# Performance work log

Hardware: AMD Instinct MI355X
Metric: run time of the kernel (lower is better)

The kernel has to match this reference:

```python
"""One inference step (1 layer) of a hybrid decoder: parallel short gated convolution + mLSTM
matrix memory branches merged by per-channel sigmoid gates, then a squared-ReLU MLP, with
DeepNorm post-LayerNorm residuals. One set of weights serves two request groups.

Inputs:
  x_prompt    (BATCH, SEQ, D_MODEL)        new sequences, positions 0..SEQ-1
  x_sample    (DEC_BATCH, DEC_SEQ, D_MODEL) new tokens at positions PAST_LEN..PAST_LEN+DEC_SEQ-1
  state_conv  (DEPTH, DEC_BATCH, CONV_W-1, D_CONV)    last 2 rows of the conv input C*(W_h x)
  state_C     (DEPTH, DEC_BATCH, N_HEADS, D_HEAD, D_HEAD) stabilised mLSTM matrix memory (k x v)
  state_n     (DEPTH, DEC_BATCH, N_HEADS, D_HEAD)     stabilised mLSTM normaliser vector
  state_m     (DEPTH, DEC_BATCH, N_HEADS)             mLSTM running-max stabiliser
  weights with leading DEPTH axis (see setup_inputs).
Output tuple:
  (y_prompt (BATCH,SEQ,D_MODEL), y_sample (DEC_BATCH,DEC_SEQ,D_MODEL),
   conv_prompt (DEPTH,BATCH,CONV_W-1,D_CONV), conv_sample (DEPTH,DEC_BATCH,CONV_W-1,D_CONV),
   C_prompt (DEPTH,BATCH,N_HEADS,D_HEAD,D_HEAD), C_sample (DEPTH,DEC_BATCH,N_HEADS,D_HEAD,D_HEAD),
   n_prompt (DEPTH,BATCH,N_HEADS,D_HEAD), n_sample (DEPTH,DEC_BATCH,N_HEADS,D_HEAD),
   m_prompt (DEPTH,BATCH,N_HEADS), m_sample (DEPTH,DEC_BATCH,N_HEADS))
"""
import jax, jax.numpy as jnp
from jax import lax

D_MODEL = 1024
BATCH = 8
SEQ = 2048
DEPTH = 1
DEC_BATCH = 128
DEC_SEQ = 4

D_CONV = D_MODEL
CONV_W = 3
N_HEADS = 4
D_HEAD = D_MODEL // N_HEADS
D_MLSTM = N_HEADS * D_HEAD
D_FF = 4 * D_MODEL
CHUNK = 128
LN_EPS = 1e-5
ALPHA = (2.0 * DEPTH) ** 0.25
BETA = (8.0 * DEPTH) ** -0.25
F_BIAS_LO = 3.0
F_BIAS_HI = 6.0
D_IN = 3 * D_CONV + 4 * D_MLSTM + 2 * N_HEADS + 2 * D_MODEL


def _split_points():
    sizes = (D_CONV, D_CONV, D_CONV, D_MLSTM, D_MLSTM, D_MLSTM, D_MLSTM,
             N_HEADS, N_HEADS, D_MODEL, D_MODEL)
    pts, acc = [], 0
    for s in sizes[:-1]:
        acc += s
        pts.append(acc)
    return pts


def layer_norm(x, g, b):
    xf = x.astype(jnp.float32)
    mu = jnp.mean(xf, axis=-1, keepdims=True)
    xc = xf - mu
    var = jnp.mean(xc * xc, axis=-1, keepdims=True)
    y = xc * lax.rsqrt(var + LN_EPS) * g.astype(jnp.float32) + b.astype(jnp.float32)
    return y.astype(x.dtype)


def short_conv(u, buf, w):
    """Causal depthwise conv of width CONV_W. u (B,T,Dc), buf (B,CONV_W-1,Dc), w (CONV_W,Dc)."""
    T = u.shape[1]
    up = jnp.concatenate([buf.astype(u.dtype), u], axis=1)
    y = up[:, 0:T] * w[0]
    for j in range(1, CONV_W):
        y = y + up[:, j:j + T] * w[j]
    return y, up[:, -(CONV_W - 1):]


def mlstm_chunkwise(q, k, v, logi, logf, C0, n0, m0, chunk):
    """Exact per-token mLSTM in chunkwise-parallel form with running-max stabiliser.
    q,k,v (B,T,H,D) f32; logi, logf (B,T,H) f32; C0 (B,H,D,D); n0 (B,H,D); m0 (B,H).
    Returns h (B,T,H,D) and final (C, n, m) in stabilised form."""
    Bsz, T, H, D = q.shape
    nc = T // chunk
    L = chunk

    def to_chunks(a):
        return a.reshape(Bsz, nc, L, H, D).transpose(1, 0, 3, 2, 4)

    def g_chunks(a):
        return a.reshape(Bsz, nc, L, H).transpose(1, 0, 3, 2)

    mask = jnp.tril(jnp.ones((L, L), dtype=bool))

    def step(carry, xs):
        C, n, m = carry
        qc, kc, vc, ic, fc = xs
        b = jnp.cumsum(fc, axis=-1)
        inter = b + m[..., None]
        Dm = b[..., :, None] - b[..., None, :] + ic[..., None, :]
        Dm = jnp.where(mask, Dm, -jnp.inf)
        m_t = jnp.maximum(inter, jnp.max(Dm, axis=-1))
        w_inter = jnp.exp(inter - m_t)
        S = jnp.einsum('bhtd,bhsd->bhts', qc, kc) * jnp.exp(Dm - m_t[..., None])
        num = (w_inter[..., None] * jnp.einsum('bhtd,bhdv->bhtv', qc, C)
               + jnp.einsum('bhts,bhsv->bhtv', S, vc))
        den = w_inter * jnp.einsum('bhtd,bhd->bht', qc, n) + jnp.sum(S, axis=-1)
        h = num / jnp.maximum(jnp.abs(den), jnp.exp(-m_t))[..., None]
        m_new = m_t[..., -1]
        decay = jnp.exp(b[..., -1] + m - m_new)
        ws = jnp.exp(ic + b[..., -1:] - b - m_new[..., None])
        C_new = decay[..., None, None] * C + jnp.einsum('bhs,bhsd,bhsv->bhdv', ws, kc, vc)
        n_new = decay[..., None] * n + jnp.einsum('bhs,bhsd->bhd', ws, kc)
        return (C_new, n_new, m_new), h

    (C, n, m), hs = lax.scan(step, (C0, n0, m0),
                             (to_chunks(q), to_chunks(k), to_chunks(v), g_chunks(logi), g_chunks(logf)))
    h = hs.transpose(1, 0, 3, 2, 4).reshape(Bsz, T, H, D)
    return h, C, n, m


def hybrid_layer(x, conv_buf, C0, n0, m0, chunk, w_in, b_gate, conv_w, w_conv_out, mh_g,
                 w_m_out, w_o, ln1_g, ln1_b, w_ff1, w_ff2, ln2_g, ln2_b):
    Bsz, T, _ = x.shape
    f32 = jnp.float32
    z = x @ w_in
    (bg, cg, hc, q, k, v, o, ig, fg, gc, gm) = jnp.split(z, _split_points(), axis=-1)
    conv, new_buf = short_conv(cg * hc, conv_buf, conv_w)
    y_conv = (bg * conv) @ w_conv_out
    qf = q.reshape(Bsz, T, N_HEADS, D_HEAD).astype(f32)
    kf = k.reshape(Bsz, T, N_HEADS, D_HEAD).astype(f32) * (D_HEAD ** -0.5)
    vf = v.reshape(Bsz, T, N_HEADS, D_HEAD).astype(f32)
    bgf = b_gate.astype(f32)
    logi = ig.astype(f32) + bgf[:N_HEADS]
    logf = jax.nn.log_sigmoid(fg.astype(f32) + bgf[N_HEADS:])
    h, C, n, m = mlstm_chunkwise(qf, kf, vf, logi, logf, C0.astype(f32), n0.astype(f32),
                                 m0.astype(f32), chunk)
    mu = jnp.mean(h, axis=-1, keepdims=True)
    hc_ = h - mu
    h = hc_ * lax.rsqrt(jnp.mean(hc_ * hc_, axis=-1, keepdims=True) + LN_EPS)
    h = h.reshape(Bsz, T, D_MLSTM) * mh_g.astype(f32) * jax.nn.sigmoid(o.astype(f32))
    y_m = h.astype(x.dtype) @ w_m_out
    merged = jax.nn.sigmoid(gc) * y_conv + jax.nn.sigmoid(gm) * y_m
    x1 = layer_norm(ALPHA * x + merged @ w_o, ln1_g, ln1_b)
    hid = jnp.square(jax.nn.relu(x1 @ w_ff1))
    x2 = layer_norm(ALPHA * x1 + hid @ w_ff2, ln2_g, ln2_b)
    dt = x.dtype
    return x2, new_buf.astype(dt), C.astype(dt), n.astype(dt), m.astype(dt)


def setup_inputs(seed: int = 0) -> dict:
    key = jax.random.key(seed)
    ks = jax.random.split(key, 24)
    nrm = lambda kk, shape, s: jax.random.normal(kk, shape, jnp.float32) * s
    f_bias = jnp.linspace(F_BIAS_LO, F_BIAS_HI, N_HEADS, dtype=jnp.float32)
    b_gate = jnp.concatenate([
        nrm(ks[9], (DEPTH, N_HEADS), 0.1),
        f_bias[None, :] + nrm(ks[10], (DEPTH, N_HEADS), 0.1)], axis=-1)
    return {
        "x_prompt": nrm(ks[0], (BATCH, SEQ, D_MODEL), 1.0),
        "x_sample": nrm(ks[1], (DEC_BATCH, DEC_SEQ, D_MODEL), 1.0),
        "state_conv": nrm(ks[2], (DEPTH, DEC_BATCH, CONV_W - 1, D_CONV), 1.0),
        "state_C": nrm(ks[3], (DEPTH, DEC_BATCH, N_HEADS, D_HEAD, D_HEAD), 0.1),
        "state_n": nrm(ks[4], (DEPTH, DEC_BATCH, N_HEADS, D_HEAD), 0.1),
        "state_m": 1.0 + nrm(ks[5], (DEPTH, DEC_BATCH, N_HEADS), 0.5),
        "w_in": nrm(ks[6], (DEPTH, D_MODEL, D_IN), D_MODEL ** -0.5),
        "b_gate": b_gate,
        "conv_w": nrm(ks[7], (DEPTH, CONV_W, D_CONV), CONV_W ** -0.5),
        "w_conv_out": nrm(ks[8], (DEPTH, D_CONV, D_MODEL), BETA * D_CONV ** -0.5),
        "mh_g": 1.0 + nrm(ks[11], (DEPTH, D_MLSTM), 0.02),
        "w_m_out": nrm(ks[12], (DEPTH, D_MLSTM, D_MODEL), BETA * D_MLSTM ** -0.5),
        "w_o": nrm(ks[13], (DEPTH, D_MODEL, D_MODEL), BETA * D_MODEL ** -0.5),
        "ln1_g": 1.0 + nrm(ks[14], (DEPTH, D_MODEL), 0.02),
        "ln1_b": nrm(ks[15], (DEPTH, D_MODEL), 0.02),
        "w_ff1": nrm(ks[16], (DEPTH, D_MODEL, D_FF), BETA * D_MODEL ** -0.5),
        "w_ff2": nrm(ks[17], (DEPTH, D_FF, D_MODEL), BETA * D_FF ** -0.5),
        "ln2_g": 1.0 + nrm(ks[18], (DEPTH, D_MODEL), 0.02),
        "ln2_b": nrm(ks[19], (DEPTH, D_MODEL), 0.02),
    }


def reference(x_prompt, x_sample, state_conv, state_C, state_n, state_m, w_in, b_gate, conv_w,
              w_conv_out, mh_g, w_m_out, w_o, ln1_g, ln1_b, w_ff1, w_ff2, ln2_g, ln2_b):
    dt = x_prompt.dtype
    chunk_p = CHUNK if SEQ % CHUNK == 0 else SEQ
    xp, xs = x_prompt, x_sample
    cp_l, cs_l, Cp_l, Cs_l, np_l, ns_l, mp_l, ms_l = [], [], [], [], [], [], [], []
    for l in range(DEPTH):
        params = (w_in[l], b_gate[l], conv_w[l], w_conv_out[l], mh_g[l], w_m_out[l], w_o[l],
                  ln1_g[l], ln1_b[l], w_ff1[l], w_ff2[l], ln2_g[l], ln2_b[l])
        xp, cp, Cp, np_, mp = hybrid_layer(
            xp, jnp.zeros((BATCH, CONV_W - 1, D_CONV), dt),
            jnp.zeros((BATCH, N_HEADS, D_HEAD, D_HEAD), jnp.float32),
            jnp.zeros((BATCH, N_HEADS, D_HEAD), jnp.float32),
            jnp.zeros((BATCH, N_HEADS), jnp.float32), chunk_p, *params)
        xs, cs, Cs, ns, ms = hybrid_layer(
            xs, state_conv[l], state_C[l], state_n[l], state_m[l], DEC_SEQ, *params)
        cp_l.append(cp); cs_l.append(cs); Cp_l.append(Cp); Cs_l.append(Cs)
        np_l.append(np_); ns_l.append(ns); mp_l.append(mp); ms_l.append(ms)
    return (xp, xs, jnp.stack(cp_l), jnp.stack(cs_l), jnp.stack(Cp_l), jnp.stack(Cs_l),
            jnp.stack(np_l), jnp.stack(ns_l), jnp.stack(mp_l), jnp.stack(ms_l))
```

## Files before the change

### kernel.hip

```cpp
#include <hip/hip_runtime.h>
#include <hip/hip_cooperative_groups.h>
#include <cstdio>
namespace cg = cooperative_groups;

#ifndef PHMASK
#define PHMASK 1023
#endif
#ifndef MK_MULTI
#define MK_MULTI 0
#endif

#define LAS __attribute__((address_space(3)))
typedef unsigned short bf16_t;
typedef short bf16x8 __attribute__((ext_vector_type(8)));
typedef float f32x4 __attribute__((ext_vector_type(4)));
typedef float f32x2 __attribute__((ext_vector_type(2)));
typedef unsigned u32x4 __attribute__((ext_vector_type(4)));
typedef unsigned u32x2 __attribute__((ext_vector_type(2)));

constexpr int DM = 1024, NPROMPT = 8 * 2048, NSAMPLE = 128 * 4, NTOK = NPROMPT + NSAMPLE;
constexpr int SEQ = 2048, NH = 4, DH = 256, DFF = 4096, DIN = 9224, NZ = 9216, ZC = 5120;
constexpr float ALPHA = 1.189207115002721f;
constexpr float LN_EPS = 1e-5f;
constexpr int Z_BG = 0, Z_U = 1024, Z_O = 2048, Z_GC = 3072, Z_GM = 4096;
// ... 221 lines not shown
#undef PG8_WAIT_L
#undef PG8_BAR
#undef PG8_SCHED
}
}
using pg8::Unit;

#define EPI_LOOP_BEGIN \
    _Pragma("unroll") for (int ai = 0; ai < 2; ++ai) _Pragma("unroll") for (int m = 0; m < 4; ++m) { const int row = u.pm * 256 + ai * 128 + wr * 64 + m * 16 + fr; \
    _Pragma("unroll") for (int bj = 0; bj < 2; ++bj) { const int lc = bj * 128 + wc * 32 + 8 * fq; const f32x4 v0 = acc[ai][bj][m][0], v1 = acc[ai][bj][m][1];
#define EPI_LOOP_END } }

struct EpiZ {
    bf16_t* Z; bf16_t* QKV; bf16_t* KT;
    __device__ __forceinline__ void operator()(const f32x4 (&acc)[2][2][4][2], const Unit& u, int wr, int wc, int fr, int fq) const {
        const int pn = u.pn;
        if (pn >= 4 && pn < 12) {
#pragma unroll
            for (int ai = 0; ai < 2; ++ai)
#pragma unroll
                for (int m = 0; m < 4; ++m) { const int row = u.pm * 256 + ai * 128 + wr * 64 + m * 16 + fr;
                    const f32x4 a0 = acc[ai][0][m][0] * acc[ai][1][m][0], a1 = acc[ai][0][m][1] * acc[ai][1][m][1];
                    u32x4 w; w.x = cvt_pk_bf16(a0[0], a0[1]); w.y = cvt_pk_bf16(a0[2], a0[3]); w.z = cvt_pk_bf16(a1[0], a1[1]); w.w = cvt_pk_bf16(a1[2], a1[3]);
                    *(u32x4*)(Z + (size_t)row * ZC + Z_U + (pn - 4) * 128 + wc * 32 + 8 * fq) = w; }
            return;
        }
        if (pn >= 12 && pn < 24) {
            const int grp = (pn - 12) >> 2, hh = (pn - 12) & 3;
            bf16_t* dst = QKV + (size_t)grp * NTOK * DM;
            EPI_LOOP_BEGIN
                const size_t rr = row < NPROMPT ? (size_t)((row >> 11) * 4 + hh) * SEQ + (row & 2047) : (size_t)HM_SAMPLE0 + (size_t)(((row - NPROMPT) >> 2) * 4 + hh) * 4 + ((row - NPROMPT) & 3);
                u32x4 w; w.x = cvt_pk_bf16(v0[0], v0[1]); w.y = cvt_pk_bf16(v0[2], v0[3]); w.z = cvt_pk_bf16(v1[0], v1[1]); w.w = cvt_pk_bf16(v1[2], v1[3]);
                *(u32x4*)(dst + rr * 256 + lc) = w;
                if (grp == 1 && row < NPROMPT) {
                    bf16_t* kt = KT + ((size_t)(((row >> 11) * 4 + hh) * 256 + lc)) * SEQ + (row & 2047);
                    kt[0 * SEQ] = (bf16_t)(w.x & 0xffff); kt[1 * SEQ] = (bf16_t)(w.x >> 16); kt[2 * SEQ] = (bf16_t)(w.y & 0xffff); kt[3 * SEQ] = (bf16_t)(w.y >> 16);
                    kt[4 * SEQ] = (bf16_t)(w.z & 0xffff); kt[5 * SEQ] = (bf16_t)(w.z >> 16); kt[6 * SEQ] = (bf16_t)(w.w & 0xffff); kt[7 * SEQ] = (bf16_t)(w.w >> 16);
                }
            EPI_LOOP_END
            return;
        }
        const int zc0 = pn < 4 ? pn * 256 : Z_O + (pn - 24) * 256;
        const bool sg = pn >= 24;
        EPI_LOOP_BEGIN
            f32x4 a0 = v0, a1 = v1;
            if (sg) {
#pragma unroll
                for (int j = 0; j < 4; ++j) { a0[j] = sigmoidf_(a0[j]); a1[j] = sigmoidf_(a1[j]); }
            }
            u32x4 w; w.x = cvt_pk_bf16(a0[0], a0[1]); w.y = cvt_pk_bf16(a0[2], a0[3]); w.z = cvt_pk_bf16(a1[0], a1[1]); w.w = cvt_pk_bf16(a1[2], a1[3]);
            *(u32x4*)(Z + (size_t)row * ZC + zc0 + lc) = w;
        EPI_LOOP_END
    }
};
struct EpiGate {
    bf16_t* O; const bf16_t* T; const bf16_t* Z; int gcol; int add;
    __device__ __forceinline__ void operator()(const f32x4 (&acc)[2][2][4][2], const Unit& u, int wr, int wc, int fr, int fq) const {
        EPI_LOOP_BEGIN
            const int col = u.pn * 256 + lc;
            const u32x4 gw = *(const u32x4*)(Z + (size_t)row * ZC + gcol + col);
            f32x4 a0, a1;
            a0[0] = bf_lo(gw.x) * v0[0]; a0[1] = bf_hi(gw.x) * v0[1]; a0[2] = bf_lo(gw.y) * v0[2]; a0[3] = bf_hi(gw.y) * v0[3];
            a1[0] = bf_lo(gw.z) * v1[0]; a1[1] = bf_hi(gw.z) * v1[1]; a1[2] = bf_lo(gw.w) * v1[2]; a1[3] = bf_hi(gw.w) * v1[3];
            if (add) { const u32x4 tw = *(const u32x4*)(T + (size_t)row * DM + col);
                a0[0] += bf_lo(tw.x); a0[1] += bf_hi(tw.x); a0[2] += bf_lo(tw.y); a0[3] += bf_hi(tw.y); a1[0] += bf_lo(tw.z); a1[1] += bf_hi(tw.z); a1[2] += bf_lo(tw.w); a1[3] += bf_hi(tw.w); }
            u32x4 w; w.x = cvt_pk_bf16(a0[0], a0[1]); w.y = cvt_pk_bf16(a0[2], a0[3]); w.z = cvt_pk_bf16(a1[0], a1[1]); w.w = cvt_pk_bf16(a1[2], a1[3]);
            *(u32x4*)(O + (size_t)row * DM + col) = w;
        EPI_LOOP_END
    }
};
#define EPI_SLAB_PATH \
        if (u.ks >= 0) { float* sl = SL + (size_t)u.ks * NSAMPLE * DM; \
            EPI_LOOP_BEGIN \
                float* dp = sl + (size_t)(row - NPROMPT) * DM + u.pn * 256 + lc; *(f32x4*)dp = v0; *(f32x4*)(dp + 4) = v1; \
            EPI_LOOP_END \
            return; }
struct EpiResX {
    float* R; const float* xp; const float* xs; float* SL;
    __device__ __forceinline__ void operator()(const f32x4 (&acc)[2][2][4][2], const Unit& u, int wr, int wc, int fr, int fq) const {
        EPI_SLAB_PATH
        EPI_LOOP_BEGIN
            const int col = u.pn * 256 + lc;
            const float* xr = (row < NPROMPT ? xp + (size_t)row * DM : xs + (size_t)(row - NPROMPT) * DM) + col;
            const f32x4 x0 = *(const f32x4*)xr, x1 = *(const f32x4*)(xr + 4);
            *(f32x4*)(R + (size_t)row * DM + col) = x0 * ALPHA + v0; *(f32x4*)(R + (size_t)row * DM + col + 4) = x1 * ALPHA + v1;
        EPI_LOOP_END
    }
};
struct EpiResB {
    float* R; const bf16_t* X1; float* SL;
    __device__ __forceinline__ void operator()(const f32x4 (&acc)[2][2][4][2], const Unit& u, int wr, int wc, int fr, int fq) const {
        EPI_SLAB_PATH
        EPI_LOOP_BEGIN
            const int col = u.pn * 256 + lc;
            const u32x4 xw = *(const u32x4*)(X1 + (size_t)row * DM + col);
            f32x4 a0, a1;
            a0[0] = bf_lo(xw.x) * ALPHA + v0[0]; a0[1] = bf_hi(xw.x) * ALPHA + v0[1]; a0[2] = bf_lo(xw.y) * ALPHA + v0[2]; a0[3] = bf_hi(xw.y) * ALPHA + v0[3];
            a1[0] = bf_lo(xw.z) * ALPHA + v1[0]; a1[1] = bf_hi(xw.z) * ALPHA + v1[1]; a1[2] = bf_lo(xw.w) * ALPHA + v1[2]; a1[3] = bf_hi(xw.w) * ALPHA + v1[3];
            *(f32x4*)(R + (size_t)row * DM + col) = a0; *(f32x4*)(R + (size_t)row * DM + col + 4) = a1;
        EPI_LOOP_END
    }
};
struct EpiHid {
    bf16_t* Hd;
    __device__ __forceinline__ void operator()(const f32x4 (&acc)[2][2][4][2], const Unit& u, int wr, int wc, int fr, int fq) const {
        EPI_LOOP_BEGIN
            const int col = u.pn * 256 + lc;
            f32x4 a0, a1;
#pragma unroll
            for (int j = 0; j < 4; ++j) { const float r0 = fmaxf(v0[j], 0.f), r1 = fmaxf(v1[j], 0.f); a0[j] = r0 * r0; a1[j] = r1 * r1; }
            u32x4 w; w.x = cvt_pk_bf16(a0[0], a0[1]); w.y = cvt_pk_bf16(a0[2], a0[3]); w.z = cvt_pk_bf16(a1[0], a1[1]); w.w = cvt_pk_bf16(a1[2], a1[3]);
            *(u32x4*)(Hd + (size_t)row * DFF + col) = w;
        EPI_LOOP_END
    }
};

__device__ __forceinline__ void transpose_item(const float* W, int ldw, int K, int src0, bf16_t* WT, int dst0, int kb, float scale, LAS float* scr, int lane) {
    const int k0 = kb * 64;
#pragma unroll 8
    for (int i = 0; i < 32; ++i) { const int kk = 2 * i + (lane >> 5); scr[kk * 33 + (lane & 31)] = W[(size_t)(k0 + kk) * ldw + src0 + (lane & 31)]; }
    LDS_WAIT();
    const int c = lane & 7;
#pragma unroll
    for (int j = 0; j < 4; ++j) { const int n = (lane >> 3) + 8 * j; const LAS float* s = scr + (8 * c) * 33 + n;
        u32x4 o; o.x = cvt_pk_bf16(s[0 * 33] * scale, s[1 * 33] * scale); o.y = cvt_pk_bf16(s[2 * 33] * scale, s[3 * 33] * scale);
        o.z = cvt_pk_bf16(s[4 * 33] * scale, s[5 * 33] * scale); o.w = cvt_pk_bf16(s[6 * 33] * scale, s[7 * 33] * scale);
        *(u32x4*)(WT + (size_t)(dst0 + n) * K + k0 + 8 * c) = o; }
    LDS_WAIT();
}
__device__ __forceinline__ void phase0(const Params& p, LAS unsigned char* lds) {
    const int tid = threadIdx.x, wid = tid >> 6, lane = tid & 63;
    const int gw = blockIdx.x * 8 + wid, NGW = gridDim.x * 8;
// ... 19 lines not shown
        r -= I_F1;
        { const int kb = r & 63, nb = r >> 6; transpose_item(p.w_ff2, DM, DFF, nb * 32, (bf16_t*)(p.ws + WS_W2), nb * 32, kb, 1.0f, scr, lane); }
    }
    bf16_t* XB = (bf16_t*)(p.ws + WS_XB); float* G = (float*)(p.ws + WS_G);
    for (int r = gw; r < NTOK; r += NGW) {
        const float* xr = xrow(p, r);
        float g8[8];
#pragma unroll
        for (int j = 0; j < 8; ++j) g8[j] = 0.f;
#pragma unroll
        for (int j = 0; j < 4; ++j) { const int k = j * 256 + lane * 4; const f32x4 v = *(const f32x4*)(xr + k);
            u32x2 w; w.x = cvt_pk_bf16(v[0], v[1]); w.y = cvt_pk_bf16(v[2], v[3]); *(u32x2*)(XB + (size_t)r * DM + k) = w;
#pragma unroll
            for (int e = 0; e < 4; ++e) { const f32x4 wa = *(const LAS f32x4*)(wg + (k + e) * 8), wb = *(const LAS f32x4*)(wg + (k + e) * 8 + 4);
#pragma unroll
                for (int q = 0; q < 4; ++q) { g8[q] += v[e] * wa[q]; g8[4 + q] += v[e] * wb[q]; } } }
#pragma unroll
        for (int j = 0; j < 8; ++j) g8[j] = wave_sum(g8[j]);
        if (lane < 4) { G[(size_t)r * 8 + lane] = g8[0] * (lane == 0) + g8[1] * (lane == 1) + g8[2] * (lane == 2) + g8[3] * (lane == 3) + p.b_gate[lane]; }
        else if (lane < 8) { const float f = g8[4] * (lane == 4) + g8[5] * (lane == 5) + g8[6] * (lane == 6) + g8[7] * (lane == 7) + p.b_gate[lane];
            G[(size_t)r * 8 + lane] = fminf(f, 0.f) - log1pf(__expf(-fabsf(f))); }
    }
    __syncthreads();
}

constexpr int KS_LD = 264, VT_LD = 136;
constexpr int L_KSH = 0, L_CT = 128 * KS_LD * 2, L_VT = L_CT + 48 * KS_LD * 2, L_VW = L_VT + 48 * VT_LD * 2, L_SC = L_VW + 48 * VT_LD * 2;
__device__ __forceinline__ void mlstm_prompt_item(const Params& p, LAS unsigned char* lds, int bh, int vs) {
    const int tid = threadIdx.x, wid = __builtin_amdgcn_readfirstlane(tid >> 6), lane = tid & 63, li = lane & 15, kg = lane >> 4;
    const int b = bh >> 2, h = bh & 3, j0 = vs * 32;
    LAS bf16_t* Ksh = (LAS bf16_t*)(lds + L_KSH); LAS bf16_t* CTsh = (LAS bf16_t*)(lds + L_CT); LAS bf16_t* VTsh = (LAS bf16_t*)(lds + L_VT); LAS bf16_t* VWsh = (LAS bf16_t*)(lds + L_VW);
    LAS float* sA = (LAS float*)(lds + L_SC); LAS float* sG = sA + 128; LAS float* sB = sG + 128;
    const bf16_t* QH = (const bf16_t*)(p.ws + WS_QKV) + (size_t)bh * SEQ * 256; const bf16_t* KH = QH + (size_t)NTOK * DM; const bf16_t* VH = KH + (size_t)NTOK * DM;
    const bf16_t* KT = (const bf16_t*)(p.ws + WS_KT) + (size_t)bh * 256 * SEQ; const float* G = (const float*)(p.ws + WS_G) + (size_t)b * SEQ * 8; bf16_t* H = (bf16_t*)(p.ws + WS_H);
    for (int e = tid; e < 48 * KS_LD / 2; e += 512) ((LAS unsigned*)CTsh)[e] = 0u;
    for (int e = tid; e < 16 * VT_LD; e += 512) { const int rr = e / VT_LD; VTsh[32 * VT_LD + e] = rr == 0 ? (bf16_t)0x3F80 : (bf16_t)0; VWsh[32 * VT_LD + e] = 0; }
    f32x4 Cacc[2][3];
#pragma unroll
    for (int db = 0; db < 2; ++db)
#pragma unroll
        for (int jb = 0; jb < 3; ++jb) Cacc[db][jb] = (f32x4){0.f, 0.f, 0.f, 0.f};
    float m_prev = 0.f;
    const int vs_s = tid >> 2, vs_q = tid & 3;
    u32x4 kp[8]; u32x4 vp; bf16x8 qf[8]; float gi0 = 0.f, gf0 = 0.f, gi1 = 0.f, gf1 = 0.f;
#pragma unroll
    for (int i = 0; i < 8; ++i) kp[i] = *(const u32x4*)(KH + (size_t)(i * 512 + tid) * 8);
    vp = *(const u32x4*)(VH + (size_t)vs_s * 256 + j0 + vs_q * 8);
#pragma unroll
    for (int kk = 0; kk < 8; ++kk) qf[kk] = *(const bf16x8*)(QH + (size_t)(16 * wid + li) * 256 + kk * 32 + kg * 8);
    if (wid == 0) { gi0 = G[(size_t)lane * 8 + h]; gf0 = G[(size_t)lane * 8 + 4 + h]; gi1 = G[(size_t)(64 + lane) * 8 + h]; gf1 = G[(size_t)(64 + lane) * 8 + 4 + h]; }
    for (int c = 0; c < 16; ++c) {
        const int t0 = c * 128, tn = (c < 15 ? c + 1 : c) * 128;
        if (wid == 0) {
            float b0 = gf0, b1 = gf1;
#pragma unroll
            for (int o = 1; o < 64; o <<= 1) { const float x0 = __shfl_up(b0, o), x1 = __shfl_up(b1, o); if (lane >= o) { b0 += x0; b1 += x1; } }
            b1 += __shfl(b0, 63);
            const float a0 = gi0 - b0, a1 = gi1 - b1;
            float p0 = a0, p1 = a1;
#pragma unroll
            for (int o = 1; o < 64; o <<= 1) { const float x0 = __shfl_up(p0, o), x1 = __shfl_up(p1, o); if (lane >= o) { p0 = fmaxf(p0, x0); p1 = fmaxf(p1, x1); } }
            p1 = fmaxf(p1, __shfl(p0, 63));
            sA[lane] = a0; sA[64 + lane] = a1; sG[lane] = fmaxf(m_prev, p0); sG[64 + lane] = fmaxf(m_prev, p1); sB[lane] = b0; sB[64 + lane] = b1;
            gi0 = G[(size_t)(tn + lane) * 8 + h]; gf0 = G[(size_t)(tn + lane) * 8 + 4 + h]; gi1 = G[(size_t)(tn + 64 + lane) * 8 + h]; gf1 = G[(size_t)(tn + 64 + lane) * 8 + 4 + h];
        }
        __syncthreads();
        const float g_last = sG[127], b_last = sB[127];
#pragma unroll
        for (int i = 0; i < 8; ++i) { const int pc = i * 512 + tid, row = pc >> 5, c8 = pc & 31; *(LAS u32x4*)(Ksh + row * KS_LD + c8 * 8) = kp[i]; }
        {
            const float wsv = __expf(sA[vs_s] - g_last);
            const unsigned vw[4] = {vp.x, vp.y, vp.z, vp.w};
#pragma unroll
            for (int e = 0; e < 4; ++e) { const int j = vs_q * 8 + 2 * e; const float lo = bf_lo(vw[e]), hi = bf_hi(vw[e]);
                VTsh[j * VT_LD + vs_s] = (bf16_t)(vw[e] & 0xffff); VTsh[(j + 1) * VT_LD + vs_s] = (bf16_t)(vw[e] >> 16);
                const unsigned sw = cvt_pk_bf16(lo * wsv, hi * wsv);
                VWsh[j * VT_LD + vs_s] = (bf16_t)(sw & 0xffff); VWsh[(j + 1) * VT_LD + vs_s] = (bf16_t)(sw >> 16); }
            if (vs_q == 0) VWsh[32 * VT_LD + vs_s] = (bf16_t)(cvt_pk_bf16(wsv, 0.f) & 0xffff);
        }
        __syncthreads();
        bf16x8 ktf[2][4];
#pragma unroll
        for (int db = 0; db < 2; ++db)
#pragma unroll
            for (int k2 = 0; k2 < 4; ++k2) ktf[db][k2] = *(const bf16x8*)(KT + (size_t)((2 * wid + db) * 16 + li) * SEQ + t0 + k2 * 32 + kg * 8);
        {
            const int t_loc = 16 * wid + li;
            const float g_t = sG[t_loc], b_t = sB[t_loc];
            f32x4 ST[8];
#pragma unroll
            for (int sb = 0; sb < 8; ++sb) ST[sb] = (f32x4){0.f, 0.f, 0.f, 0.f};
#pragma unroll
            for (int kk = 0; kk < 8; ++kk) {
                bf16x8 kf[8];
#pragma unroll
                for (int sb = 0; sb < 8; ++sb) kf[sb] = *(const LAS bf16x8*)(Ksh + (sb * 16 + li) * KS_LD + kk * 32 + kg * 8);
#pragma unroll
                for (int sb = 0; sb < 8; ++sb) ST[sb] = __builtin_amdgcn_mfma_f32_16x16x32_bf16(kf[sb], qf[kk], ST[sb], 0, 0, 0);
            }
#pragma unroll
            for (int sb = 0; sb < 8; ++sb) { const f32x4 av = *(const LAS f32x4*)(sA + sb * 16 + kg * 4);
#pragma unroll
                for (int r = 0; r < 4; ++r) { const float wgt = __expf(av[r] - g_t); const bool ok = (sb * 16 + kg * 4 + r) <= t_loc; ST[sb][r] = ok ? ST[sb][r] * wgt : 0.f; } }
#pragma unroll
            for (int i = 0; i < 8; ++i) kp[i] = *(const u32x4*)(KH + (size_t)tn * 256 + (size_t)(i * 512 + tid) * 8);
            vp = *(const u32x4*)(VH + (size_t)(tn + vs_s) * 256 + j0 + vs_q * 8);
            f32x4 nt[3], it[3];
#pragma unroll
            for (int jb = 0; jb < 3; ++jb) { nt[jb] = (f32x4){0.f, 0.f, 0.f, 0.f}; it[jb] = (f32x4){0.f, 0.f, 0.f, 0.f}; }
#pragma unroll
            for (int k2 = 0; k2 < 4; ++k2) {
                u32x4 pw; pw.x = cvt_pk_bf16(ST[2 * k2][0], ST[2 * k2][1]); pw.y = cvt_pk_bf16(ST[2 * k2][2], ST[2 * k2][3]);
                pw.z = cvt_pk_bf16(ST[2 * k2 + 1][0], ST[2 * k2 + 1][1]); pw.w = cvt_pk_bf16(ST[2 * k2 + 1][2], ST[2 * k2 + 1][3]);
                bf16x8 pf; __builtin_memcpy(&pf, &pw, 16);
#pragma unroll
                for (int jb = 0; jb < 3; ++jb) { const LAS bf16_t* vr = VTsh + (jb * 16 + li) * VT_LD + k2 * 32 + kg * 4;
                    u32x4 vw4; const u32x2 lo = *(const LAS u32x2*)vr, hi = *(const LAS u32x2*)(vr + 16); vw4.x = lo.x; vw4.y = lo.y; vw4.z = hi.x; vw4.w = hi.y;
                    bf16x8 vf; __builtin_memcpy(&vf, &vw4, 16);
                    nt[jb] = __builtin_amdgcn_mfma_f32_16x16x32_bf16(vf, pf, nt[jb], 0, 0, 0); } }
#pragma unroll
            for (int kk = 0; kk < 8; ++kk)
#pragma unroll
                for (int jb = 0; jb < 3; ++jb) { const bf16x8 cf = *(const LAS bf16x8*)(CTsh + (jb * 16 + li) * KS_LD + kk * 32 + kg * 8);
                    it[jb] = __builtin_amdgcn_mfma_f32_16x16x32_bf16(cf, qf[kk], it[jb], 0, 0, 0); }
#pragma unroll
            for (int kk = 0; kk < 8; ++kk) qf[kk] = *(const bf16x8*)(QH + (size_t)(tn + 16 * wid + li) * 256 + kk * 32 + kg * 8);
            const float w_int = __expf(m_prev - g_t);
#pragma unroll
            for (int jb = 0; jb < 3; ++jb) nt[jb] = nt[jb] + it[jb] * w_int;
            const float den = __shfl(nt[2][0], li);
            const float rden = 1.0f / fmaxf(fabsf(den), __expf(-(b_t + g_t)));
#pragma unroll
            for (int jb = 0; jb < 2; ++jb) { u32x2 w; w.x = cvt_pk_bf16(nt[jb][0] * rden, nt[jb][1] * rden); w.y = cvt_pk_bf16(nt[jb][2] * rden, nt[jb][3] * rden);
                *(u32x2*)(H + (size_t)(b * SEQ + t0 + t_loc) * DM + h * 256 + j0 + jb * 16 + kg * 4) = w; }
        }
        __syncthreads();
        {
            const float decay = __expf(m_prev - g_last);
#pragma unroll
            for (int db = 0; db < 2; ++db)
#pragma unroll
                for (int jb = 0; jb < 3; ++jb) Cacc[db][jb] = Cacc[db][jb] * decay;
#pragma unroll
            for (int k2 = 0; k2 < 4; ++k2)
#pragma unroll
                for (int jb = 0; jb < 3; ++jb) { const bf16x8 vf = *(const LAS bf16x8*)(VWsh + (jb * 16 + li) * VT_LD + k2 * 32 + kg * 8);
#pragma unroll
                    for (int db = 0; db < 2; ++db) Cacc[db][jb] = __builtin_amdgcn_mfma_f32_16x16x32_bf16(ktf[db][k2], vf, Cacc[db][jb], 0, 0, 0); }
#pragma unroll
            for (int db = 0; db < 2; ++db)
#pragma unroll
                for (int jb = 0; jb < 3; ++jb) { u32x2 w; w.x = cvt_pk_bf16(Cacc[db][jb][0], Cacc[db][jb][1]); w.y = cvt_pk_bf16(Cacc[db][jb][2], Cacc[db][jb][3]);
                    *(LAS u32x2*)(CTsh + (jb * 16 + li) * KS_LD + (2 * wid + db) * 16 + kg * 4) = w; }
            m_prev = b_last + g_last;
        }
    }
#pragma unroll
    for (int db = 0; db < 2; ++db) { const int d0 = (2 * wid + db) * 16 + kg * 4;
#pragma unroll
        for (int jb = 0; jb < 2; ++jb)
#pragma unroll
            for (int r = 0; r < 4; ++r) p.out[O_CP + ((size_t)(bh * 256 + d0 + r)) * 256 + j0 + jb * 16 + li] = Cacc[db][jb][r];
        if (vs == 0 && li == 0) {
#pragma unroll
            for (int r = 0; r < 4; ++r) p.out[O_NP + (size_t)bh * 256 + d0 + r] = Cacc[db][2][r]; } }
    if (vs == 0 && tid == 0) p.out[O_MP + bh] = m_prev;
    __syncthreads();
}

__device__ __forceinline__ void mlstm_sample_item(const Params& p, LAS unsigned char* lds, int item) {
    const int tid = threadIdx.x, bs = item >> 2, h = item & 3, tok0 = NPROMPT + bs * 4;
    LAS float* sq = (LAS float*)lds; LAS float* sk = sq + 1024; LAS float* sv = sk + 1024; LAS float* sn0 = sv + 1024; LAS float* sdot = sn0 + 256; LAS float* sc = sdot + 32; LAS float* sred = sc + 64;
    const bf16_t* QS = (const bf16_t*)(p.ws + WS_QKV) + ((size_t)HM_SAMPLE0 + (size_t)item * 4) * 256;
    const float* G = (const float*)(p.ws + WS_G); bf16_t* H = (bf16_t*)(p.ws + WS_H);
    const int c4 = tid & 63, rw = tid >> 6, col = c4 * 4;
    const float* C0 = p.sC + (size_t)item * 65536 + (size_t)(rw * 32) * 256 + col; float* C1 = p.out + O_CS + (size_t)item * 65536 + (size_t)(rw * 32) * 256 + col;
    f32x4 cv[8];
#pragma unroll
    for (int j = 0; j < 8; ++j) cv[j] = __builtin_nontemporal_load((const f32x4*)(C0 + j * 256));
    for (int e = tid; e < 3072; e += 512) { const int which = e >> 10, idx = e & 1023; sq[e] = bf2f(QS[(size_t)which * NTOK * DM + idx]); }
    if (tid < 256) sn0[tid] = p.sn[(size_t)item * 256 + tid];
// ... 110 lines not shown
        for (int j = 0; j < 4; ++j) { const int r = rb + j * rstep; if (r < NTOK) conv_unit(p, Z, AC, r, ch, cw, uw[j], bw[j], w1[j], w2[j]); }
    }
}

__device__ __forceinline__ void hn_items(const Params& p) {
    const bf16_t* Z = (const bf16_t*)(p.ws + WS_Z); const bf16_t* H = (const bf16_t*)(p.ws + WS_H); bf16_t* HN = (bf16_t*)(p.ws + WS_HN);
    const int lane = threadIdx.x & 63, gw = blockIdx.x * 8 + (threadIdx.x >> 6), NGW = gridDim.x * 8, c0 = lane * 16;
    f32x4 mg[4];
#pragma unroll
    for (int j = 0; j < 4; ++j) mg[j] = *(const f32x4*)(p.mh_g + c0 + 4 * j);
    for (int r = gw; r < NTOK; r += NGW) {
        const u32x4 h0 = *(const u32x4*)(H + (size_t)r * DM + c0), h1 = *(const u32x4*)(H + (size_t)r * DM + c0 + 8);
        const u32x4 o0 = *(const u32x4*)(Z + (size_t)r * ZC + Z_O + c0), o1 = *(const u32x4*)(Z + (size_t)r * ZC + Z_O + c0 + 8);
        const unsigned hw[8] = {h0.x, h0.y, h0.z, h0.w, h1.x, h1.y, h1.z, h1.w}, ow[8] = {o0.x, o0.y, o0.z, o0.w, o1.x, o1.y, o1.z, o1.w};
        float v[16]; float s = 0.f;
#pragma unroll
        for (int e = 0; e < 8; ++e) { v[2 * e] = bf_lo(hw[e]); v[2 * e + 1] = bf_hi(hw[e]); s += v[2 * e] + v[2 * e + 1]; }
        s += __shfl_xor(s, 1); s += __shfl_xor(s, 2); s += __shfl_xor(s, 4); s += __shfl_xor(s, 8);
        const float mean = s * (1.0f / 256.0f); float q = 0.f;
#pragma unroll
        for (int e = 0; e < 16; ++e) { v[e] -= mean; q += v[e] * v[e]; }
        q += __shfl_xor(q, 1); q += __shfl_xor(q, 2); q += __shfl_xor(q, 4); q += __shfl_xor(q, 8);
        const float rstd = 1.0f / sqrtf(q * (1.0f / 256.0f) + LN_EPS);
        unsigned ww[8];
#pragma unroll
        for (int e = 0; e < 8; ++e) { const float g0 = mg[(2 * e) >> 2][(2 * e) & 3], g1 = mg[(2 * e + 1) >> 2][(2 * e + 1) & 3];
            ww[e] = cvt_pk_bf16(v[2 * e] * rstd * g0 * bf_lo(ow[e]), v[2 * e + 1] * rstd * g1 * bf_hi(ow[e])); }
        u32x4 w0, w1; w0.x = ww[0]; w0.y = ww[1]; w0.z = ww[2]; w0.w = ww[3]; w1.x = ww[4]; w1.y = ww[5]; w1.z = ww[6]; w1.w = ww[7];
        *(u32x4*)(HN + (size_t)r * DM + c0) = w0; *(u32x4*)(HN + (size_t)r * DM + c0 + 8) = w1;
    }
}

template <bool OUT_F32>
__device__ __forceinline__ void ln_rows(const float* R, const float* gam, const float* bet, void* out, const float* SL, int NS, const float* xs, const bf16_t* X1) {
    const int lane = threadIdx.x & 63, gw = blockIdx.x * 8 + (threadIdx.x >> 6), NGW = gridDim.x * 8;
    f32x4 gv[4], bv[4];
#pragma unroll
    for (int j = 0; j < 4; ++j) { gv[j] = *(const f32x4*)(gam + j * 256 + lane * 4); bv[j] = *(const f32x4*)(bet + j * 256 + lane * 4); }
    for (int r = gw; r < NTOK; r += NGW) {
        f32x4 v[4]; float s = 0.f;
        if (r < NPROMPT) {
#pragma unroll
            for (int j = 0; j < 4; ++j) v[j] = *(const f32x4*)(R + (size_t)r * DM + j * 256 + lane * 4);
        } else {
            const int rs = r - NPROMPT;
#pragma unroll
            for (int j = 0; j < 4; ++j) { const int cc = j * 256 + lane * 4;
                if (xs) v[j] = *(const f32x4*)(xs + (size_t)rs * DM + cc) * ALPHA;
                else { const u32x2 w = *(const u32x2*)(X1 + (size_t)r * DM + cc); v[j] = (f32x4){bf_lo(w.x), bf_hi(w.x), bf_lo(w.y), bf_hi(w.y)} * ALPHA; }
                for (int k = 0; k < NS; ++k) v[j] += *(const f32x4*)(SL + ((size_t)k * NSAMPLE + rs) * DM + cc); }
        }
#pragma unroll
        for (int j = 0; j < 4; ++j) s += (v[j][0] + v[j][1]) + (v[j][2] + v[j][3]);
        const float mean = wave_sum(s) * (1.0f / DM); float q = 0.f;
#pragma unroll
        for (int j = 0; j < 4; ++j) { v[j] = v[j] - mean; q += (v[j][0] * v[j][0] + v[j][1] * v[j][1]) + (v[j][2] * v[j][2] + v[j][3] * v[j][3]); }
        const float rstd = 1.0f / sqrtf(wave_sum(q) * (1.0f / DM) + LN_EPS);
#pragma unroll
        for (int j = 0; j < 4; ++j) { const f32x4 y = v[j] * rstd * gv[j] + bv[j];
            if (OUT_F32) *(f32x4*)((float*)out + (size_t)r * DM + j * 256 + lane * 4) = y;
            else { u32x2 w; w.x = cvt_pk_bf16(y[0], y[1]); w.y = cvt_pk_bf16(y[2], y[3]); *(u32x2*)((bf16_t*)out + (size_t)r * DM + j * 256 + lane * 4) = w; } }
    }
}

__global__ void __launch_bounds__(512, 2) mega(Params p) {
    extern __shared__ __attribute__((aligned(16))) unsigned char shm_raw[];
    LAS unsigned char* lds = (LAS unsigned char*)shm_raw;
    const int G = gridDim.x, c = blockIdx.x;
    unsigned char* ws = p.ws;
    volatile LAS unsigned* xst = (volatile LAS unsigned*)(lds + 131072);
    if (threadIdx.x == 0) { xst[0] = 0u; xst[1] = 0u; }
    __syncthreads();
    const XcdBarrier xb = xcd_barrier_post((unsigned*)(ws + WS_BAR), xst);
    if (p.ph_hi > 64) cg::this_grid().sync();
#if MK_MULTI
#define PH_SYNC(k)
#else
#define PH_SYNC(k) do { if (p.ph_lo <= (k) && (k) + 1 < p.ph_hi) xcd_barrier(xb); } while (0)
#endif
#define PH_ON(k) (((PHMASK >> (k)) & 1) && p.ph_lo <= (k) && (k) < p.ph_hi)
#ifndef REPMASK
#define REPMASK 0
#endif
    if (PH_ON(0)) phase0(p, lds);
    PH_SYNC(0);
    if (PH_ON(1)) { pg8::StaticOrder S; S.init(NTOK, NZ, DM, G, c); pg8::Gemm g{(const bf16_t*)(ws + WS_XB), (const bf16_t*)(ws + WS_WIN), NTOK, NZ, DM};
        EpiZ E{(bf16_t*)(ws + WS_Z), (bf16_t*)(ws + WS_QKV), (bf16_t*)(ws + WS_KT)}; pg8::gemm_phase(lds, g, S, E); }
    PH_SYNC(1);
    if (PH_ON(2)) {
        for (int it = c; it < 256; it += G) { const int xcd = it & 7, idx = it >> 3; mlstm_prompt_item(p, lds, xcd * 4 + (idx >> 3), idx & 7); }
        for (int it = c; it < 512; it += G) mlstm_sample_item(p, lds, it);
        conv_items(p);
    }
    PH_SYNC(2);
    if (PH_ON(3)) { hn_items(p);
        pg8::StaticOrder S; S.init(NTOK, DM, DM, G, c); pg8::Gemm g{(const bf16_t*)(ws + WS_AC), (const bf16_t*)(ws + WS_WC), NTOK, DM, DM};
        EpiGate E{(bf16_t*)(ws + WS_XB), nullptr, (const bf16_t*)(ws + WS_Z), Z_GC, 0}; pg8::gemm_phase(lds, g, S, E); }
    PH_SYNC(3);
    if (PH_ON(4)) { pg8::StaticOrder S; S.init(NTOK, DM, DM, G, c); pg8::Gemm g{(const bf16_t*)(ws + WS_HN), (const bf16_t*)(ws + WS_WM), NTOK, DM, DM};
        EpiGate E{(bf16_t*)(ws + WS_AC), (const bf16_t*)(ws + WS_XB), (const bf16_t*)(ws + WS_Z), Z_GM, 1}; pg8::gemm_phase(lds, g, S, E); }
    PH_SYNC(4);
    if (PH_ON(5)) { pg8::SplitOrder S; S.init(DM, 4, G, c); pg8::Gemm g{(const bf16_t*)(ws + WS_AC), (const bf16_t*)(ws + WS_WO), NTOK, DM, DM};
        EpiResX E{(float*)(ws + WS_R), p.xp, p.xs, (float*)(ws + WS_KT)}; pg8::gemm_phase(lds, g, S, E); }
    PH_SYNC(5);
    if (PH_ON(6)) ln_rows<false>((const float*)(ws + WS_R), p.ln1g, p.ln1b, ws + WS_H, (const float*)(ws + WS_KT), 4, p.xs, nullptr);
    PH_SYNC(6);
    if (PH_ON(7)) { pg8::StaticOrder S; S.init(NTOK, DFF, DM, G, c); pg8::Gemm g{(const bf16_t*)(ws + WS_H), (const bf16_t*)(ws + WS_W1), NTOK, DFF, DM};
        EpiHid E{(bf16_t*)(ws + WS_HID)}; pg8::gemm_phase(lds, g, S, E); }
    PH_SYNC(7);
    if (PH_ON(8)) { pg8::SplitOrder S; S.init(DFF, 16, G, c); pg8::Gemm g{(const bf16_t*)(ws + WS_HID), (const bf16_t*)(ws + WS_W2), NTOK, DM, DFF};
        EpiResB E{(float*)(ws + WS_R), (const bf16_t*)(ws + WS_H), (float*)(ws + WS_KT)}; pg8::gemm_phase(lds, g, S, E); }
    PH_SYNC(8);
    if (PH_ON(9)) ln_rows<true>((const float*)(ws + WS_R), p.ln2g, p.ln2b, p.out + O_Y, (const float*)(ws + WS_KT), 16, nullptr, (const bf16_t*)(ws + WS_H));
#if MK_MULTI
    if (p.ph_lo == 11) { for (int it = c; it < 512; it += G) mlstm_sample_item(p, lds, it); }
    if (p.ph_lo == 12) conv_items(p);
    if (p.ph_lo == 10) { for (int it = c; it < 256; it += G) { const int xcd = it & 7, idx = it >> 3; mlstm_prompt_item(p, lds, xcd * 4 + (idx >> 3), idx & 7); } }
#endif
}

extern "C" void kernel_launch(void* const* d_in, const int* in_sizes, int n_in, void* d_out, int out_size, void* d_ws, size_t ws_size, hipStream_t stream) {
    static int grid = 0;
    if (grid == 0) {
        if (n_in != 19 || ws_size < WS_END) { fprintf(stderr, "kernel_launch: unexpected inputs (n_in %d, ws %zu, need %zu)\n", n_in, ws_size, (size_t)WS_END); grid = -1; return; }
        int dev = 0, cus = 0, per_cu = 0;
        hipGetDevice(&dev); hipDeviceGetAttribute(&cus, hipDeviceAttributeMultiprocessorCount, dev);
        hipFuncSetAttribute((const void*)mega, hipFuncAttributeMaxDynamicSharedMemorySize, LDS_BYTES);
        hipOccupancyMaxActiveBlocksPerMultiprocessor(&per_cu, (const void*)mega, 512, LDS_BYTES);
        if (per_cu < 1 || cus < 1) { fprintf(stderr, "kernel_launch: occupancy query says %d blocks/CU on %d CUs\n", per_cu, cus); grid = -1; return; }
        grid = cus;
    }
    if (grid < 0) return;
    Params p{};
    const float** f = (const float**)&p;
    for (int i = 0; i < 19; ++i) f[i] = (const float*)d_in[i];
    p.out = (float*)d_out; p.ws = (unsigned char*)d_ws;
#if MK_MULTI
    for (int ph = 0; ph < 10; ++ph) for (int rep = 0; rep < ((REPMASK >> ph) & 1) + 1; ++rep) { p.ph_lo = ph; p.ph_hi = ph + 1; hipLaunchKernelGGL(mega, dim3(grid), dim3(512), LDS_BYTES, stream, p); }
#ifdef EXTRA_PH
    { p.ph_lo = EXTRA_PH; p.ph_hi = EXTRA_PH + 1; hipLaunchKernelGGL(mega, dim3(grid), dim3(512), LDS_BYTES, stream, p); }
#endif
#else
    p.ph_lo = 0; p.ph_hi = 10;
    if (hipMemsetAsync((char*)d_ws + WS_BAR, 0, 16384, stream) != hipSuccess) { fprintf(stderr, "memset failed\n"); return; }
    void* args[] = {&p};
    hipError_t e = hipLaunchCooperativeKernel((const void*)mega, dim3(grid), dim3(512), args, LDS_BYTES, stream);
// ... 4 lines not shown
```

Before: 1.208 ms.

## Drop global K-transpose buffer, use LDS transpose reads, store residuals as bf16

```diff
diff --git a/kernel.hip b/kernel.hip
--- a/kernel.hip
+++ b/kernel.hip
@@ -277,11 +277,6 @@
                 const size_t rr = row < NPROMPT ? (size_t)((row >> 11) * 4 + hh) * SEQ + (row & 2047) : (size_t)HM_SAMPLE0 + (size_t)(((row - NPROMPT) >> 2) * 4 + hh) * 4 + ((row - NPROMPT) & 3);
                 u32x4 w; w.x = cvt_pk_bf16(v0[0], v0[1]); w.y = cvt_pk_bf16(v0[2], v0[3]); w.z = cvt_pk_bf16(v1[0], v1[1]); w.w = cvt_pk_bf16(v1[2], v1[3]);
                 *(u32x4*)(dst + rr * 256 + lc) = w;
-                if (grp == 1 && row < NPROMPT) {
-                    bf16_t* kt = KT + ((size_t)(((row >> 11) * 4 + hh) * 256 + lc)) * SEQ + (row & 2047);
-                    kt[0 * SEQ] = (bf16_t)(w.x & 0xffff); kt[1 * SEQ] = (bf16_t)(w.x >> 16); kt[2 * SEQ] = (bf16_t)(w.y & 0xffff); kt[3 * SEQ] = (bf16_t)(w.y >> 16);
-                    kt[4 * SEQ] = (bf16_t)(w.z & 0xffff); kt[5 * SEQ] = (bf16_t)(w.z >> 16); kt[6 * SEQ] = (bf16_t)(w.w & 0xffff); kt[7 * SEQ] = (bf16_t)(w.w >> 16);
-                }
             EPI_LOOP_END
             return;
         }
@@ -321,19 +316,21 @@
             EPI_LOOP_END \
             return; }
 struct EpiResX {
-    float* R; const float* xp; const float* xs; float* SL;
+    bf16_t* R; const float* xp; const float* xs; float* SL;
     __device__ __forceinline__ void operator()(const f32x4 (&acc)[2][2][4][2], const Unit& u, int wr, int wc, int fr, int fq) const {
         EPI_SLAB_PATH
         EPI_LOOP_BEGIN
             const int col = u.pn * 256 + lc;
             const float* xr = (row < NPROMPT ? xp + (size_t)row * DM : xs + (size_t)(row - NPROMPT) * DM) + col;
             const f32x4 x0 = *(const f32x4*)xr, x1 = *(const f32x4*)(xr + 4);
-            *(f32x4*)(R + (size_t)row * DM + col) = x0 * ALPHA + v0; *(f32x4*)(R + (size_t)row * DM + col + 4) = x1 * ALPHA + v1;
+            const f32x4 a0 = x0 * ALPHA + v0, a1 = x1 * ALPHA + v1;
+            u32x4 w; w.x = cvt_pk_bf16(a0[0], a0[1]); w.y = cvt_pk_bf16(a0[2], a0[3]); w.z = cvt_pk_bf16(a1[0], a1[1]); w.w = cvt_pk_bf16(a1[2], a1[3]);
+            *(u32x4*)(R + (size_t)row * DM + col) = w;
         EPI_LOOP_END
     }
 };
 struct EpiResB {
-    float* R; const bf16_t* X1; float* SL;
+    bf16_t* R; const bf16_t* X1; float* SL;
     __device__ __forceinline__ void operator()(const f32x4 (&acc)[2][2][4][2], const Unit& u, int wr, int wc, int fr, int fq) const {
         EPI_SLAB_PATH
         EPI_LOOP_BEGIN
@@ -342,7 +339,8 @@
             f32x4 a0, a1;
             a0[0] = bf_lo(xw.x) * ALPHA + v0[0]; a0[1] = bf_hi(xw.x) * ALPHA + v0[1]; a0[2] = bf_lo(xw.y) * ALPHA + v0[2]; a0[3] = bf_hi(xw.y) * ALPHA + v0[3];
             a1[0] = bf_lo(xw.z) * ALPHA + v1[0]; a1[1] = bf_hi(xw.z) * ALPHA + v1[1]; a1[2] = bf_lo(xw.w) * ALPHA + v1[2]; a1[3] = bf_hi(xw.w) * ALPHA + v1[3];
-            *(f32x4*)(R + (size_t)row * DM + col) = a0; *(f32x4*)(R + (size_t)row * DM + col + 4) = a1;
+            u32x4 w; w.x = cvt_pk_bf16(a0[0], a0[1]); w.y = cvt_pk_bf16(a0[2], a0[3]); w.z = cvt_pk_bf16(a1[0], a1[1]); w.w = cvt_pk_bf16(a1[2], a1[3]);
+            *(u32x4*)(R + (size_t)row * DM + col) = w;
         EPI_LOOP_END
     }
 };
@@ -428,7 +426,7 @@
     LAS bf16_t* Ksh = (LAS bf16_t*)(lds + L_KSH); LAS bf16_t* CTsh = (LAS bf16_t*)(lds + L_CT); LAS bf16_t* VTsh = (LAS bf16_t*)(lds + L_VT); LAS bf16_t* VWsh = (LAS bf16_t*)(lds + L_VW);
     LAS float* sA = (LAS float*)(lds + L_SC); LAS float* sG = sA + 128; LAS float* sB = sG + 128;
     const bf16_t* QH = (const bf16_t*)(p.ws + WS_QKV) + (size_t)bh * SEQ * 256; const bf16_t* KH = QH + (size_t)NTOK * DM; const bf16_t* VH = KH + (size_t)NTOK * DM;
-    const bf16_t* KT = (const bf16_t*)(p.ws + WS_KT) + (size_t)bh * 256 * SEQ; const float* G = (const float*)(p.ws + WS_G) + (size_t)b * SEQ * 8; bf16_t* H = (bf16_t*)(p.ws + WS_H);
+    const float* G = (const float*)(p.ws + WS_G) + (size_t)b * SEQ * 8; bf16_t* H = (bf16_t*)(p.ws + WS_H);
     for (int e = tid; e < 48 * KS_LD / 2; e += 512) ((LAS unsigned*)CTsh)[e] = 0u;
     for (int e = tid; e < 16 * VT_LD; e += 512) { const int rr = e / VT_LD; VTsh[32 * VT_LD + e] = rr == 0 ? (bf16_t)0x3F80 : (bf16_t)0; VWsh[32 * VT_LD + e] = 0; }
     f32x4 Cacc[2][3];
@@ -474,12 +472,10 @@
                 VWsh[j * VT_LD + vs_s] = (bf16_t)(sw & 0xffff); VWsh[(j + 1) * VT_LD + vs_s] = (bf16_t)(sw >> 16); }
             if (vs_q == 0) VWsh[32 * VT_LD + vs_s] = (bf16_t)(cvt_pk_bf16(wsv, 0.f) & 0xffff);
         }
+#pragma unroll
+        for (int i = 0; i < 8; ++i) kp[i] = *(const u32x4*)(KH + (size_t)tn * 256 + (size_t)(i * 512 + tid) * 8);
+        vp = *(const u32x4*)(VH + (size_t)(tn + vs_s) * 256 + j0 + vs_q * 8);
         __syncthreads();
-        bf16x8 ktf[2][4];
-#pragma unroll
-        for (int db = 0; db < 2; ++db)
-#pragma unroll
-            for (int k2 = 0; k2 < 4; ++k2) ktf[db][k2] = *(const bf16x8*)(KT + (size_t)((2 * wid + db) * 16 + li) * SEQ + t0 + k2 * 32 + kg * 8);
         {
             const int t_loc = 16 * wid + li;
             const float g_t = sG[t_loc], b_t = sB[t_loc];
@@ -488,19 +484,19 @@
             for (int sb = 0; sb < 8; ++sb) ST[sb] = (f32x4){0.f, 0.f, 0.f, 0.f};
 #pragma unroll
             for (int kk = 0; kk < 8; ++kk) {
-                bf16x8 kf[8];
-#pragma unroll
-                for (int sb = 0; sb < 8; ++sb) kf[sb] = *(const LAS bf16x8*)(Ksh + (sb * 16 + li) * KS_LD + kk * 32 + kg * 8);
-#pragma unroll
-                for (int sb = 0; sb < 8; ++sb) ST[sb] = __builtin_amdgcn_mfma_f32_16x16x32_bf16(kf[sb], qf[kk], ST[sb], 0, 0, 0);
+#pragma unroll
+                for (int hf = 0; hf < 2; ++hf) {
+                    bf16x8 kf[4];
+#pragma unroll
+                    for (int sb = 0; sb < 4; ++sb) kf[sb] = *(const LAS bf16x8*)(Ksh + ((hf * 4 + sb) * 16 + li) * KS_LD + kk * 32 + kg * 8);
+#pragma unroll
+                    for (int sb = 0; sb < 4; ++sb) ST[hf * 4 + sb] = __builtin_amdgcn_mfma_f32_16x16x32_bf16(kf[sb], qf[kk], ST[hf * 4 + sb], 0, 0, 0);
+                }
             }
 #pragma unroll
             for (int sb = 0; sb < 8; ++sb) { const f32x4 av = *(const LAS f32x4*)(sA + sb * 16 + kg * 4);
 #pragma unroll
                 for (int r = 0; r < 4; ++r) { const float wgt = __expf(av[r] - g_t); const bool ok = (sb * 16 + kg * 4 + r) <= t_loc; ST[sb][r] = ok ? ST[sb][r] * wgt : 0.f; } }
-#pragma unroll
-            for (int i = 0; i < 8; ++i) kp[i] = *(const u32x4*)(KH + (size_t)tn * 256 + (size_t)(i * 512 + tid) * 8);
-            vp = *(const u32x4*)(VH + (size_t)(tn + vs_s) * 256 + j0 + vs_q * 8);
             f32x4 nt[3], it[3];
 #pragma unroll
             for (int jb = 0; jb < 3; ++jb) { nt[jb] = (f32x4){0.f, 0.f, 0.f, 0.f}; it[jb] = (f32x4){0.f, 0.f, 0.f, 0.f}; }
@@ -537,12 +533,27 @@
             for (int db = 0; db < 2; ++db)
 #pragma unroll
                 for (int jb = 0; jb < 3; ++jb) Cacc[db][jb] = Cacc[db][jb] * decay;
+            u32x2 kt2[2][4][2];
+            {
+                const unsigned tb = (unsigned)(uintptr_t)(lds + L_KSH) + (unsigned)(((kg * 8 + (li >> 2)) * KS_LD + (2 * wid) * 16 + 4 * (li & 3)) * 2);
+#pragma unroll
+                for (int db = 0; db < 2; ++db)
+#pragma unroll
+                    for (int k2 = 0; k2 < 4; ++k2)
+#pragma unroll
+                        for (int hf = 0; hf < 2; ++hf)
+                            asm volatile("ds_read_b64_tr_b16 %0, %1 offset:%2" : "=&v"(kt2[db][k2][hf]) : "v"(tb), "i"(((k2 * 32 + hf * 4) * KS_LD + db * 16) * 2) : "memory");
+#pragma unroll
+                for (int db = 0; db < 2; ++db)
+                    asm volatile("s_waitcnt lgkmcnt(0)" : "+v"(kt2[db][0][0]), "+v"(kt2[db][0][1]), "+v"(kt2[db][1][0]), "+v"(kt2[db][1][1]), "+v"(kt2[db][2][0]), "+v"(kt2[db][2][1]), "+v"(kt2[db][3][0]), "+v"(kt2[db][3][1]) :: "memory");
+            }
 #pragma unroll
             for (int k2 = 0; k2 < 4; ++k2)
 #pragma unroll
                 for (int jb = 0; jb < 3; ++jb) { const bf16x8 vf = *(const LAS bf16x8*)(VWsh + (jb * 16 + li) * VT_LD + k2 * 32 + kg * 8);
 #pragma unroll
-                    for (int db = 0; db < 2; ++db) Cacc[db][jb] = __builtin_amdgcn_mfma_f32_16x16x32_bf16(ktf[db][k2], vf, Cacc[db][jb], 0, 0, 0); }
+                    for (int db = 0; db < 2; ++db) { u32x4 kw; kw.x = kt2[db][k2][0].x; kw.y = kt2[db][k2][0].y; kw.z = kt2[db][k2][1].x; kw.w = kt2[db][k2][1].y; bf16x8 kf8; __builtin_memcpy(&kf8, &kw, 16);
+                        Cacc[db][jb] = __builtin_amdgcn_mfma_f32_16x16x32_bf16(kf8, vf, Cacc[db][jb], 0, 0, 0); } }
 #pragma unroll
             for (int db = 0; db < 2; ++db)
 #pragma unroll
@@ -719,7 +730,7 @@
 }
 
 template <bool OUT_F32>
-__device__ __forceinline__ void ln_rows(const float* R, const float* gam, const float* bet, void* out, const float* SL, int NS, const float* xs, const bf16_t* X1) {
+__device__ __forceinline__ void ln_rows(const bf16_t* R, const float* gam, const float* bet, void* out, const float* SL, int NS, const float* xs, const bf16_t* X1) {
     const int lane = threadIdx.x & 63, gw = blockIdx.x * 8 + (threadIdx.x >> 6), NGW = gridDim.x * 8;
     f32x4 gv[4], bv[4];
 #pragma unroll
@@ -728,7 +739,7 @@
         f32x4 v[4]; float s = 0.f;
         if (r < NPROMPT) {
 #pragma unroll
-            for (int j = 0; j < 4; ++j) v[j] = *(const f32x4*)(R + (size_t)r * DM + j * 256 + lane * 4);
+            for (int j = 0; j < 4; ++j) { const u32x2 w = *(const u32x2*)(R + (size_t)r * DM + j * 256 + lane * 4); v[j] = (f32x4){bf_lo(w.x), bf_hi(w.x), bf_lo(w.y), bf_hi(w.y)}; }
         } else {
             const int rs = r - NPROMPT;
 #pragma unroll
@@ -788,17 +799,17 @@
         EpiGate E{(bf16_t*)(ws + WS_AC), (const bf16_t*)(ws + WS_XB), (const bf16_t*)(ws + WS_Z), Z_GM, 1}; pg8::gemm_phase(lds, g, S, E); }
     PH_SYNC(4);
     if (PH_ON(5)) { pg8::SplitOrder S; S.init(DM, 4, G, c); pg8::Gemm g{(const bf16_t*)(ws + WS_AC), (const bf16_t*)(ws + WS_WO), NTOK, DM, DM};
-        EpiResX E{(float*)(ws + WS_R), p.xp, p.xs, (float*)(ws + WS_KT)}; pg8::gemm_phase(lds, g, S, E); }
+        EpiResX E{(bf16_t*)(ws + WS_R), p.xp, p.xs, (float*)(ws + WS_KT)}; pg8::gemm_phase(lds, g, S, E); }
     PH_SYNC(5);
-    if (PH_ON(6)) ln_rows<false>((const float*)(ws + WS_R), p.ln1g, p.ln1b, ws + WS_H, (const float*)(ws + WS_KT), 4, p.xs, nullptr);
+    if (PH_ON(6)) ln_rows<false>((const bf16_t*)(ws + WS_R), p.ln1g, p.ln1b, ws + WS_H, (const float*)(ws + WS_KT), 4, p.xs, nullptr);
     PH_SYNC(6);
     if (PH_ON(7)) { pg8::StaticOrder S; S.init(NTOK, DFF, DM, G, c); pg8::Gemm g{(const bf16_t*)(ws + WS_H), (const bf16_t*)(ws + WS_W1), NTOK, DFF, DM};
         EpiHid E{(bf16_t*)(ws + WS_HID)}; pg8::gemm_phase(lds, g, S, E); }
     PH_SYNC(7);
     if (PH_ON(8)) { pg8::SplitOrder S; S.init(DFF, 16, G, c); pg8::Gemm g{(const bf16_t*)(ws + WS_HID), (const bf16_t*)(ws + WS_W2), NTOK, DM, DFF};
-        EpiResB E{(float*)(ws + WS_R), (const bf16_t*)(ws + WS_H), (float*)(ws + WS_KT)}; pg8::gemm_phase(lds, g, S, E); }
+        EpiResB E{(bf16_t*)(ws + WS_R), (const bf16_t*)(ws + WS_H), (float*)(ws + WS_KT)}; pg8::gemm_phase(lds, g, S, E); }
     PH_SYNC(8);
-    if (PH_ON(9)) ln_rows<true>((const float*)(ws + WS_R), p.ln2g, p.ln2b, p.out + O_Y, (const float*)(ws + WS_KT), 16, nullptr, (const bf16_t*)(ws + WS_H));
+    if (PH_ON(9)) ln_rows<true>((const bf16_t*)(ws + WS_R), p.ln2g, p.ln2b, p.out + O_Y, (const float*)(ws + WS_KT), 16, nullptr, (const bf16_t*)(ws + WS_H));
 #if MK_MULTI
     if (p.ph_lo == 11) { for (int it = c; it < 512; it += G) mlstm_sample_item(p, lds, it); }
     if (p.ph_lo == 12) conv_items(p);
```

New measurement: 1.191 ms. Within noise of the previous version (-1.4%).
